# Optimization experiments

Measured on AMD Instinct MI355X. Metric: run time of the kernel, lower is better.

## Reference

```python
"""One inference step (DEPTH layers) of a hybrid chunk-causal streaming encoder.

Per layer: h = RMSNorm(x); ONE combined input projection h @ w_in whose columns are split among
  * head group A (Conformer convolution module, 512 channels): GLU -> causal depthwise conv (width 31)
    -> LayerNorm over channels -> swish
  * head group B (differential attention, 4 heads, q/k head dim 64 per map, value dim 128):
    softmax(q1 k1^T + bias) - lambda * softmax(q2 k2^T + bias) over the block-causal chunk mask,
    T5 relative-position bias (32 buckets, table shared by all layers), per-head RMSNorm * (1 - lambda_init)
  outputs concatenated over groups -> ONE output projection -> residual add;
then h2 = RMSNorm(x); PEER product-key single-neuron expert retrieval (16384 experts, 8 heads, top-16)
-> residual add. A final RMSNorm closes the trunk.

Inputs:
  x_prompt   (BATCH, SEQ, D_MODEL)            first SEQ frames of BATCH new streams (positions 0..SEQ-1)
  x_sample   (DEC_BATCH, DEC_SEQ, D_MODEL)    next frames of DEC_BATCH running streams (positions PAST_LEN..)
  cache_k    (DEPTH, DEC_BATCH, PAST_LEN, N_HEADS, 2, HEAD_DIM)  cached k1/k2 rows
  cache_v    (DEPTH, DEC_BATCH, PAST_LEN, N_HEADS, V_DIM)        cached value rows
  state_conv (DEPTH, DEC_BATCH, CONV_WIDTH-1, C_CONV)            last GLU outputs feeding the depthwise conv
  + weights.
Returns the tuple
  (y_prompt  (BATCH, SEQ, D_MODEL),
   y_sample  (DEC_BATCH, DEC_SEQ, D_MODEL),
   k_prompt  (DEPTH, BATCH, SEQ, N_HEADS, 2, HEAD_DIM),
   v_prompt  (DEPTH, BATCH, SEQ, N_HEADS, V_DIM),
   conv_prompt (DEPTH, BATCH, CONV_WIDTH-1, C_CONV),
   k_sample  (DEPTH, DEC_BATCH, DEC_SEQ, N_HEADS, 2, HEAD_DIM),
   v_sample  (DEPTH, DEC_BATCH, DEC_SEQ, N_HEADS, V_DIM),
   conv_sample (DEPTH, DEC_BATCH, CONV_WIDTH-1, C_CONV)).
"""
import math
import jax, jax.numpy as jnp
from jax import lax

D_MODEL = 1024
BATCH = 16
SEQ = 2048
DEPTH = 1
DEC_BATCH = 8
DEC_SEQ = 64
PAST_LEN = 2048

CHUNK = 64
D_MIX = D_MODEL
C_CONV = D_MIX // 2
CONV_WIDTH = 31
N_HEADS = 4
HEAD_DIM = (D_MIX - C_CONV) // (2 * N_HEADS)
V_DIM = 2 * HEAD_DIM
QK_WIDTH = N_HEADS * 2 * HEAD_DIM
ATTN_WIDTH = N_HEADS * V_DIM
D_IN = 2 * C_CONV + 2 * QK_WIDTH + ATTN_WIDTH
N_BUCKETS = 32
MAX_DISTANCE = 128
Q_BLOCK = 128
N_KEYS = 128
N_EXPERTS = N_KEYS * N_KEYS
R_HEADS = 8
TOPK = 16
D_QUERY = 256
D_HALF = D_QUERY // 2
PEER_BLOCK = 128
EPS = 1e-6
NEG = -1e30


def _lambda_init(layer):
    return 0.8 - 0.6 * math.exp(-0.3 * layer)


def _rmsnorm(x, g):
    xf = x.astype(jnp.float32)
    y = xf * lax.rsqrt(jnp.mean(xf * xf, axis=-1, keepdims=True) + EPS)
    return (y * g.astype(jnp.float32)).astype(x.dtype)


def _rel_bucket(rel):
    nb = N_BUCKETS // 2
    max_exact = nb // 2
    ret = jnp.where(rel > 0, nb, 0)
    n = jnp.abs(rel)
    nf = jnp.maximum(n, 1).astype(jnp.float32)
    large = max_exact + (jnp.log(nf / max_exact) / math.log(MAX_DISTANCE / max_exact)
                         * (nb - max_exact)).astype(jnp.int32)
    large = jnp.minimum(large, nb - 1)
    return ret + jnp.where(n < max_exact, n, large)


def _project(x, g_mix, w_in):
    B, S, _ = x.shape
    z = _rmsnorm(x, g_mix) @ w_in
    glu_in, q, k, v = jnp.split(z, [2 * C_CONV, 2 * C_CONV + QK_WIDTH, 2 * C_CONV + 2 * QK_WIDTH], axis=-1)
    a = glu_in[..., :C_CONV] * jax.nn.sigmoid(glu_in[..., C_CONV:])
    q = q.reshape(B, S, N_HEADS, 2, HEAD_DIM)
    k = k.reshape(B, S, N_HEADS, 2, HEAD_DIM)
    v = v.reshape(B, S, N_HEADS, V_DIM)
    return a, q, k, v


def _conv_branch(a, left, conv_w, conv_b, ln_g, ln_b):
    padded = jnp.concatenate([left, a], axis=1)
    y = lax.conv_general_dilated(padded, conv_w[:, None, :], window_strides=(1,), padding='VALID',
                                 dimension_numbers=('NWC', 'WIO', 'NWC'), feature_group_count=C_CONV)
    yf = (y + conv_b).astype(jnp.float32)
    mu = jnp.mean(yf, axis=-1, keepdims=True)
    var = jnp.mean((yf - mu) ** 2, axis=-1, keepdims=True)
    yn = (yf - mu) * lax.rsqrt(var + EPS) * ln_g.astype(jnp.float32) + ln_b.astype(jnp.float32)
    return jax.nn.silu(yn).astype(a.dtype), padded[:, -(CONV_WIDTH - 1):]


def _diff_attn(q, k, v, q_pos, k_pos, rel_bias, lam):
    logits = jnp.einsum('bqhmd,bkhmd->bhmqk', q, k).astype(jnp.float32) * (HEAD_DIM ** -0.5)
    bias = jnp.moveaxis(rel_bias[_rel_bucket(k_pos[None, :] - q_pos[:, None])].astype(jnp.float32), -1, 0)
    logits = logits + bias[None, :, None]
    mask = (k_pos[None, :] // CHUNK) <= (q_pos[:, None] // CHUNK)
    p = jax.nn.softmax(jnp.where(mask, logits, NEG), axis=-1)
    attn = p[:, :, 0] - lam * p[:, :, 1]
    return jnp.einsum('bhqk,bkhe->bqhe', attn.astype(v.dtype), v)


def _subln(o, g, lambda_init):
    of = o.astype(jnp.float32)
    y = of * lax.rsqrt(jnp.mean(of * of, axis=-1, keepdims=True) + EPS) * g.astype(jnp.float32)
    y = y * (1.0 - lambda_init)
    B, S = o.shape[:2]
    return y.reshape(B, S, ATTN_WIDTH).astype(o.dtype)


def _peer(h, w_query, sub_keys, peer_u, peer_v):
    B, S, D = h.shape
    T = B * S
    n_blk = -(-T // PEER_BLOCK)
    flat = jnp.pad(h.reshape(T, D), ((0, n_blk * PEER_BLOCK - T), (0, 0))).reshape(n_blk, PEER_BLOCK, D)

    def one_block(xb):
        q = (xb @ w_query).reshape(PEER_BLOCK, R_HEADS, 2, D_HALF)
        s = jnp.einsum('trpd,rpnd->trpn', q, sub_keys).astype(jnp.float32)
        s_top, i_top = lax.top_k(s, TOPK)
        cand = s_top[:, :, 0, :, None] + s_top[:, :, 1, None, :]
        cand_idx = i_top[:, :, 0, :, None] * N_KEYS + i_top[:, :, 1, None, :]
        best, pos = lax.top_k(cand.reshape(PEER_BLOCK, R_HEADS, TOPK * TOPK), TOPK)
        idx = jnp.take_along_axis(cand_idx.reshape(PEER_BLOCK, R_HEADS, TOPK * TOPK), pos, axis=-1)
        gate = jax.nn.softmax(best, axis=-1)
        act = jax.nn.gelu(jnp.einsum('trkd,td->trk', peer_u[idx], xb).astype(jnp.float32), approximate=False)
        coef = (gate * act).astype(xb.dtype)
        return jnp.einsum('trk,trkd->td', coef, peer_v[idx])

    out = lax.map(one_block, flat)
    return out.reshape(n_blk * PEER_BLOCK, D)[:T].reshape(B, S, D)


def setup_inputs(seed: int = 0) -> dict:
    key = jax.random.key(seed)
    ks = jax.random.split(key, 24)
    nrm = lambda k, shape, s: jax.random.normal(k, shape, jnp.float32) * s
    return {
        "x_prompt": nrm(ks[0], (BATCH, SEQ, D_MODEL), 1.0),
        "x_sample": nrm(ks[1], (DEC_BATCH, DEC_SEQ, D_MODEL), 1.0),
        "cache_k": nrm(ks[2], (DEPTH, DEC_BATCH, PAST_LEN, N_HEADS, 2, HEAD_DIM), 1.0),
        "cache_v": nrm(ks[3], (DEPTH, DEC_BATCH, PAST_LEN, N_HEADS, V_DIM), 1.0),
        "state_conv": nrm(ks[4], (DEPTH, DEC_BATCH, CONV_WIDTH - 1, C_CONV), 0.5),
        "g_mix": 1.0 + nrm(ks[5], (DEPTH, D_MODEL), 0.02),
        "w_in": nrm(ks[6], (DEPTH, D_MODEL, D_IN), D_MODEL ** -0.5),
        "conv_w": nrm(ks[7], (DEPTH, CONV_WIDTH, C_CONV), CONV_WIDTH ** -0.5),
        "conv_b": nrm(ks[8], (DEPTH, C_CONV), 0.02),
        "conv_ln_g": 1.0 + nrm(ks[9], (DEPTH, C_CONV), 0.02),
        "conv_ln_b": nrm(ks[10], (DEPTH, C_CONV), 0.02),
        "lambda_q1": nrm(ks[11], (DEPTH, HEAD_DIM), 0.1),
        "lambda_k1": nrm(ks[12], (DEPTH, HEAD_DIM), 0.1),
        "lambda_q2": nrm(ks[13], (DEPTH, HEAD_DIM), 0.1),
        "lambda_k2": nrm(ks[14], (DEPTH, HEAD_DIM), 0.1),
        "subln_g": 1.0 + nrm(ks[15], (DEPTH, V_DIM), 0.02),
        "rel_bias": nrm(ks[16], (N_BUCKETS, N_HEADS), 0.5),
        "w_out": nrm(ks[17], (DEPTH, D_MIX, D_MODEL), D_MIX ** -0.5),
        "g_ffn": 1.0 + nrm(ks[18], (DEPTH, D_MODEL), 0.02),
        "w_query": nrm(ks[19], (DEPTH, D_MODEL, R_HEADS * D_QUERY), D_MODEL ** -0.5),
        "sub_keys": nrm(ks[20], (DEPTH, R_HEADS, 2, N_KEYS, D_HALF), D_HALF ** -0.5),
        "peer_u": nrm(ks[21], (DEPTH, N_EXPERTS, D_MODEL), D_MODEL ** -0.5),
        "peer_v": nrm(ks[22], (DEPTH, N_EXPERTS, D_MODEL), 0.25),
        "g_final": 1.0 + nrm(ks[23], (D_MODEL,), 0.02),
    }


def reference(x_prompt, x_sample, cache_k, cache_v, state_conv, g_mix, w_in, conv_w, conv_b,
              conv_ln_g, conv_ln_b, lambda_q1, lambda_k1, lambda_q2, lambda_k2, subln_g, rel_bias,
              w_out, g_ffn, w_query, sub_keys, peer_u, peer_v, g_final):
    B, S, _ = x_prompt.shape
    Bd, Sd, _ = x_sample.shape
    past = cache_k.shape[2]
    pos_p = jnp.arange(S, dtype=jnp.int32)
    pos_s = past + jnp.arange(Sd, dtype=jnp.int32)
    pos_all = jnp.arange(past + Sd, dtype=jnp.int32)

    xp, xs = x_prompt, x_sample
    kp_l, vp_l, cp_l, ks_l, vs_l, cs_l = [], [], [], [], [], []
    for l in range(DEPTH):
        lam_init = _lambda_init(l)
        lam = (jnp.exp(jnp.sum(lambda_q1[l].astype(jnp.float32) * lambda_k1[l].astype(jnp.float32)))
               - jnp.exp(jnp.sum(lambda_q2[l].astype(jnp.float32) * lambda_k2[l].astype(jnp.float32)))
               + lam_init)

        a_p, q_p, k_p, v_p = _project(xp, g_mix[l], w_in[l])
        zero_left = jnp.zeros((B, CONV_WIDTH - 1, C_CONV), a_p.dtype)
        conv_p, tail_p = _conv_branch(a_p, zero_left, conv_w[l], conv_b[l], conv_ln_g[l], conv_ln_b[l])
        outs = []
        for start in range(0, S, Q_BLOCK):
            stop = start + Q_BLOCK
            outs.append(_diff_attn(q_p[:, start:stop], k_p[:, :stop], v_p[:, :stop],
                                   pos_p[start:stop], pos_p[:stop], rel_bias, lam))
        att_p = _subln(jnp.concatenate(outs, axis=1), subln_g[l], lam_init)
        xp = xp + jnp.concatenate([conv_p, att_p], axis=-1) @ w_out[l]
        xp = xp + _peer(_rmsnorm(xp, g_ffn[l]), w_query[l], sub_keys[l], peer_u[l], peer_v[l])

        a_s, q_s, k_s, v_s = _project(xs, g_mix[l], w_in[l])
        conv_s, tail_s = _conv_branch(a_s, state_conv[l], conv_w[l], conv_b[l], conv_ln_g[l], conv_ln_b[l])
        keys = jnp.concatenate([cache_k[l], k_s], axis=1)
        vals = jnp.concatenate([cache_v[l], v_s], axis=1)
        att_s = _subln(_diff_attn(q_s, keys, vals, pos_s, pos_all, rel_bias, lam), subln_g[l], lam_init)
        xs = xs + jnp.concatenate([conv_s, att_s], axis=-1) @ w_out[l]
        xs = xs + _peer(_rmsnorm(xs, g_ffn[l]), w_query[l], sub_keys[l], peer_u[l], peer_v[l])

        kp_l.append(k_p); vp_l.append(v_p); cp_l.append(tail_p)
        ks_l.append(k_s); vs_l.append(v_s); cs_l.append(tail_s)

    y_prompt = _rmsnorm(xp, g_final)
    y_sample = _rmsnorm(xs, g_final)
    return (y_prompt, y_sample, jnp.stack(kp_l), jnp.stack(vp_l), jnp.stack(cp_l),
            jnp.stack(ks_l), jnp.stack(vs_l), jnp.stack(cs_l))
```

## Files before the change

### kernel.hip

```cpp
#include <hip/hip_runtime.h>
#include <hip/hip_cooperative_groups.h>
#include <cstdio>
#include <cstdint>
#include <cmath>
namespace cg = cooperative_groups;
#define CE_(a, b) do { const float t_ = fmaxf(a, b); b = fminf(a, b); a = t_; } while (0)
#define SORT16_DESC(V, O) do { CE_(V[(O)+0], V[(O)+1]); CE_(V[(O)+2], V[(O)+3]); CE_(V[(O)+0], V[(O)+2]); CE_(V[(O)+1], V[(O)+3]); CE_(V[(O)+1], V[(O)+2]); CE_(V[(O)+4], V[(O)+5]); CE_(V[(O)+6], V[(O)+7]); CE_(V[(O)+4], V[(O)+6]); CE_(V[(O)+5], V[(O)+7]); CE_(V[(O)+5], V[(O)+6]); CE_(V[(O)+0], V[(O)+4]); CE_(V[(O)+2], V[(O)+6]); CE_(V[(O)+2], V[(O)+4]); CE_(V[(O)+1], V[(O)+5]); CE_(V[(O)+3], V[(O)+7]); CE_(V[(O)+3], V[(O)+5]); CE_(V[(O)+1], V[(O)+2]); CE_(V[(O)+3], V[(O)+4]); CE_(V[(O)+5], V[(O)+6]); CE_(V[(O)+8], V[(O)+9]); CE_(V[(O)+10], V[(O)+11]); CE_(V[(O)+8], V[(O)+10]); CE_(V[(O)+9], V[(O)+11]); CE_(V[(O)+9], V[(O)+10]); CE_(V[(O)+12], V[(O)+13]); CE_(V[(O)+14], V[(O)+15]); CE_(V[(O)+12], V[(O)+14]); CE_(V[(O)+13], V[(O)+15]); CE_(V[(O)+13], V[(O)+14]); CE_(V[(O)+8], V[(O)+12]); CE_(V[(O)+10], V[(O)+14]); CE_(V[(O)+10], V[(O)+12]); CE_(V[(O)+9], V[(O)+13]); CE_(V[(O)+11], V[(O)+15]); CE_(V[(O)+11], V[(O)+13]); CE_(V[(O)+9], V[(O)+10]); CE_(V[(O)+11], V[(O)+12]); CE_(V[(O)+13], V[(O)+14]); CE_(V[(O)+0], V[(O)+8]); CE_(V[(O)+4], V[(O)+12]); CE_(V[(O)+4], V[(O)+8]); CE_(V[(O)+2], V[(O)+10]); CE_(V[(O)+6], V[(O)+14]); CE_(V[(O)+6], V[(O)+10]); CE_(V[(O)+2], V[(O)+4]); CE_(V[(O)+6], V[(O)+8]); CE_(V[(O)+10], V[(O)+12]); CE_(V[(O)+1], V[(O)+9]); CE_(V[(O)+5], V[(O)+13]); CE_(V[(O)+5], V[(O)+9]); CE_(V[(O)+3], V[(O)+11]); CE_(V[(O)+7], V[(O)+15]); CE_(V[(O)+7], V[(O)+11]); CE_(V[(O)+3], V[(O)+5]); CE_(V[(O)+7], V[(O)+9]); CE_(V[(O)+11], V[(O)+13]); CE_(V[(O)+1], V[(O)+2]); CE_(V[(O)+3], V[(O)+4]); CE_(V[(O)+5], V[(O)+6]); CE_(V[(O)+7], V[(O)+8]); CE_(V[(O)+9], V[(O)+10]); CE_(V[(O)+11], V[(O)+12]); CE_(V[(O)+13], V[(O)+14]); } while (0)
#define BITONIC16_DESC(V, O) do { CE_(V[(O)+0], V[(O)+8]); CE_(V[(O)+1], V[(O)+9]); CE_(V[(O)+2], V[(O)+10]); CE_(V[(O)+3], V[(O)+11]); CE_(V[(O)+4], V[(O)+12]); CE_(V[(O)+5], V[(O)+13]); CE_(V[(O)+6], V[(O)+14]); CE_(V[(O)+7], V[(O)+15]); CE_(V[(O)+0], V[(O)+4]); CE_(V[(O)+1], V[(O)+5]); CE_(V[(O)+2], V[(O)+6]); CE_(V[(O)+3], V[(O)+7]); CE_(V[(O)+8], V[(O)+12]); CE_(V[(O)+9], V[(O)+13]); CE_(V[(O)+10], V[(O)+14]); CE_(V[(O)+11], V[(O)+15]); CE_(V[(O)+0], V[(O)+2]); CE_(V[(O)+1], V[(O)+3]); CE_(V[(O)+4], V[(O)+6]); CE_(V[(O)+5], V[(O)+7]); CE_(V[(O)+8], V[(O)+10]); CE_(V[(O)+9], V[(O)+11]); CE_(V[(O)+12], V[(O)+14]); CE_(V[(O)+13], V[(O)+15]); CE_(V[(O)+0], V[(O)+1]); CE_(V[(O)+2], V[(O)+3]); CE_(V[(O)+4], V[(O)+5]); CE_(V[(O)+6], V[(O)+7]); CE_(V[(O)+8], V[(O)+9]); CE_(V[(O)+10], V[(O)+11]); CE_(V[(O)+12], V[(O)+13]); CE_(V[(O)+14], V[(O)+15]); } while (0)
namespace pg8 {
#define PG8_LAS __attribute__((address_space(3)))
typedef unsigned short bf16_t;
typedef short bf16x8 __attribute__((ext_vector_type(8)));
typedef float f32x4 __attribute__((ext_vector_type(4)));
typedef unsigned u32x4 __attribute__((ext_vector_type(4)));
constexpr int BM = 256, BK = 64, HALF = 128, HTB = HALF * BK * 2  , STAGE_BYTES = 8 * HTB, NXCD = 8, WGM = 8;

__host__ __device__ __forceinline__ int lds_byte(int r, int c) { const int st = (r >> 4) * 2 + (c >> 5), rr = r & 15, cc = c & 31, ob = rr * 64 + cc * 2; return st * 1024 + (ob ^ (((ob >> 9) & 1) << 5)); }
__host__ __device__ __forceinline__ void stage_rc(int b, int& R, int& C) { const int st = b / 1024, sb = b % 1024, swz = sb ^ (((sb >> 9) & 1) << 5); R = (st >> 1) * 16 + swz / 64; C = (st & 1) * 32 + (swz % 64) / 2; }
__host__ __device__ __forceinline__ int perm32(int rho) { const int n = rho >> 4, i = rho & 15; return 8 * (i >> 2) + 4 * n + (i & 3); }

struct Unit { int pm, pn; };
struct Gemm { const bf16_t* A; const bf16_t* Bt; int M, N, K; };

struct StaticOrder {
// ... 199 lines not shown
constexpr size_t WS_SCU = 48 * MiB;
constexpr size_t WS_SCV = 49 * MiB;
constexpr size_t WS_KS = 80 * MiB;
constexpr size_t WS_VS = 97 * MiB;
constexpr size_t WS_H = 114 * MiB;
constexpr size_t WS_A = 179 * MiB;
constexpr size_t WS_Q = 212 * MiB;
constexpr size_t WS_QP = 114 * MiB;
constexpr size_t WS_KP = 245 * MiB;
constexpr size_t WS_VP = 277 * MiB;
constexpr size_t WS_MIX = 309 * MiB;
constexpr size_t WS_H2 = 309 * MiB;
constexpr size_t WS_TK = 375 * MiB;
constexpr size_t WS_IDX = 408 * MiB;
constexpr size_t WS_GATE = 425 * MiB;
constexpr size_t WS_PACT = 114 * MiB;
constexpr size_t WS_X3 = 114 * MiB;
constexpr size_t WS_COEF = 375 * MiB;
constexpr size_t WS_XG = 442 * MiB;
constexpr size_t WS_SSQ = 507 * MiB;
constexpr size_t WS_RSTD = 510 * MiB;
constexpr size_t WS_END = 511 * MiB;
static_assert(WS_H + (size_t)NT * 1024 * 2 <= WS_A && WS_A + (size_t)NT * 512 * 2 <= WS_Q && WS_Q + (size_t)NT * 512 * 2 <= WS_KP, "R1");
static_assert(WS_QP + (size_t)NT * 2048 * 2 <= WS_KP && WS_KP + (size_t)NP * 512 * 2 <= WS_VP && WS_VP + (size_t)NP * 512 * 2 <= WS_MIX, "ws map");
static_assert(WS_MIX + (size_t)NT * 1024 * 2 <= WS_TK && WS_TK + (size_t)NT * 256 * 4 <= WS_IDX && WS_IDX + (size_t)NT * 128 * 4 <= WS_GATE && WS_GATE + (size_t)NT * 128 * 4 <= WS_END, "ws map 2");
static_assert(WS_KS + (size_t)8 * SKV * 512 * 2 <= WS_VS && WS_VS + (size_t)8 * SKV * 512 * 2 <= WS_H, "ws map 3");

constexpr int RING_BYTES = 131072;
constexpr int BIAS_OFF = RING_BYTES;
constexpr int MISC_OFF = RING_BYTES + 5120;
constexpr int LDS_BYTES = MISC_OFF + 1024;
// ... 140 lines not shown
                        const int col = colbase + 128 * bj + 32 * wc + 8 * fq;
                        const f32x4 v0 = acc[ai][bj][m][0], v1 = acc[ai][bj][m][1];
                        if (sec == 0) { const f32x4 s0 = v0 * QSCALE, s1 = v1 * QSCALE; u32x4 w; w.x = cvt_pk_bf16(s0[0], s0[1]); w.y = cvt_pk_bf16(s0[2], s0[3]); w.z = cvt_pk_bf16(s1[0], s1[1]); w.w = cvt_pk_bf16(s1[2], s1[3]); *(u32x4*)(bdst + col) = w; }
                        else { u32x4 w; w.x = cvt_pk_bf16(v0[0], v0[1]); w.y = cvt_pk_bf16(v0[2], v0[3]); w.z = cvt_pk_bf16(v1[0], v1[1]); w.w = cvt_pk_bf16(v1[2], v1[3]); *(u32x4*)(bdst + col) = w;
                               __builtin_nontemporal_store(v0, (f32x4*)(fdst + col)); __builtin_nontemporal_store(v1, (f32x4*)(fdst + col + 4)); }
                    }
                }
        }
    }
};
struct EpiRes {
    static constexpr bool PERM = true, AFTER_DRAIN = false;
    const float* xp; const float* xs; bf16_t* xg; const float* gff; float* ssq;
    __device__ __forceinline__ void operator()(const f32x4 (&acc)[2][2][4][2], const Unit& u, int wr, int wc, int fr, int fq) const {
        const int row0 = u.pm * BM + wr * 64 + fr;
        f32x4 gg[2][2];
#pragma unroll
        for (int bj = 0; bj < 2; ++bj)
#pragma unroll
            for (int n = 0; n < 2; ++n) gg[bj][n] = *(const f32x4*)(gff + u.pn * BM + 128 * bj + 32 * wc + 8 * fq + 4 * n);
#pragma unroll
        for (int ai = 0; ai < 2; ++ai)
#pragma unroll
            for (int m = 0; m < 4; ++m) {
                const int row = row0 + ai * HALF + m * 16;
                const float* xr = row < NP ? xp + (size_t)row * DM : xs + (size_t)(row - NP) * DM;
                bf16_t* grow = xg + (size_t)row * DM;
                float sq = 0.f;
#pragma unroll
                for (int bj = 0; bj < 2; ++bj) {
                    const int col = u.pn * BM + 128 * bj + 32 * wc + 8 * fq;
                    const f32x4 v0 = *(const f32x4*)(xr + col) + acc[ai][bj][m][0], v1 = *(const f32x4*)(xr + col + 4) + acc[ai][bj][m][1];
                    const f32x4 h0 = v0 * gg[bj][0], h1 = v1 * gg[bj][1];
                    u32x4 w; w.x = cvt_pk_bf16(h0[0], h0[1]); w.y = cvt_pk_bf16(h0[2], h0[3]); w.z = cvt_pk_bf16(h1[0], h1[1]); w.w = cvt_pk_bf16(h1[2], h1[3]);
                    *(u32x4*)(grow + col) = w;
                    sq += ((v0[0] * v0[0] + v0[1] * v0[1]) + (v0[2] * v0[2] + v0[3] * v0[3])) + ((v1[0] * v1[0] + v1[1] * v1[1]) + (v1[2] * v1[2] + v1[3] * v1[3]));
                }
                sq += __shfl_xor(sq, 16); sq += __shfl_xor(sq, 32);
                if (fq == 0) ssq[(size_t)row * 16 + u.pn * 4 + wc] = sq;
            }
    }
};
}

__device__ __forceinline__ int winrow(int n) { return n < 1024 ? (256 * ((n & 511) >> 7) + 128 * (n >> 9) + (n & 127)) : n; }
template <bool WIN> __device__ __forceinline__ void transpose_item(const float* W, int K, int N, bf16_t* WT, LAS float* scr, int item, int lane) {
    const int nblk = N / 32, kb = item / nblk, nb = item % nblk, k0 = 64 * kb, n0 = 32 * nb;
#pragma unroll 8
    for (int i = 0; i < 32; ++i) { const int kk = 2 * i + (lane >> 5); scr[kk * 33 + (lane & 31)] = W[(size_t)(k0 + kk) * N + n0 + (lane & 31)]; }
    LDS_WAIT();
    const int c = lane & 7;
#pragma unroll
    for (int j = 0; j < 4; ++j) {
        const int n = (lane >> 3) + 8 * j; const LAS float* s = scr + (8 * c) * 33 + n;
        u32x4 o; o.x = cvtpk(s[0 * 33], s[1 * 33]); o.y = cvtpk(s[2 * 33], s[3 * 33]); o.z = cvtpk(s[4 * 33], s[5 * 33]); o.w = cvtpk(s[6 * 33], s[7 * 33]);
// ... 81 lines not shown
}
__device__ __forceinline__ void phase0(const Params& p, LAS unsigned char* lds, int tid, int lane, int wave) {
    const int gw = blockIdx.x * 8 + wave, NGW = gridDim.x * 8;
    LAS float* scr = (LAS float*)(lds + wave * 16384);
    bf16_t* WINT = (bf16_t*)(p.ws + WS_WINT);
    constexpr int I_IN = 16 * (DIN / 32);
    for (int it = gw; it < I_IN; it += NGW) transpose_item<true>(p.in[6], 1024, DIN, WINT, scr, it, lane);
    bf16_t* H = (bf16_t*)(p.ws + WS_H);
    for (int m = gw; m < NT; m += 2 * NGW) {
        const int m2 = m + NGW < NT ? m + NGW : m;
        const float* xr = m < NP ? p.in[0] + (size_t)m * DM : p.in[1] + (size_t)(m - NP) * DM;
        const float* xr2 = m2 < NP ? p.in[0] + (size_t)m2 * DM : p.in[1] + (size_t)(m2 - NP) * DM;
        rms_row2_bf16(xr, xr2, p.in[5], H + (size_t)m * DM, H + (size_t)m2 * DM, lane);
    }
}
__device__ __forceinline__ void prep_late(const Params& p, LAS unsigned char* lds, int tid, int lane, int wave, int rank, int nparts) {
    const int gw = rank * 8 + wave, NGW = nparts * 8;
    LAS float* scr = (LAS float*)(lds + wave * 16384);
    const size_t gt = (size_t)rank * 512 + tid, ngt = (size_t)nparts * 512;
    cvt_cache(p.in[2], (bf16_t*)(p.ws + WS_KS), gt, ngt);
    cvt_cache(p.in[3], (bf16_t*)(p.ws + WS_VS), gt, ngt);
    bf16_t* WOUTT = (bf16_t*)(p.ws + WS_WOUTT); bf16_t* WQT = (bf16_t*)(p.ws + WS_WQT);
    constexpr int I_OUT = 16 * (1024 / 32), I_Q = 16 * (2048 / 32);
    for (int it = gw; it < I_OUT + I_Q; it += NGW) {
        if (it < I_OUT) transpose_item<false>(p.in[17], 1024, 1024, WOUTT, scr, it, lane);
        else transpose_item<false>(p.in[19], 1024, 2048, WQT, scr, it - I_OUT, lane);
    }
    cvt_stream(p.in[20], (bf16_t*)(p.ws + WS_SK), (size_t)16 * 128 * 128 / 8, gt, ngt);
    for (int r = gw; r < 2 * 16384; r += NGW) {
        const int tb = r >> 14, e = r & 16383;
        if (tb) cvt_row_fp8<true>(p.in[22] + (size_t)e * DM, p.ws + WS_PV8, e, (float*)(p.ws + WS_SCV) + e, lane);
        else cvt_row_i8(p.in[21] + (size_t)e * DM, p.ws + WS_PU8, e, (float*)(p.ws + WS_SCU) + e, lane);
    }
}

namespace att {
constexpr int KPITCH = 272, VPITCH = 320;
constexpr int L_KV = 0, KV_BYTES = 64 * KPITCH + 64 * VPITCH  , L_X = 0  , L_BIAS = BIAS_OFF, L_CA = 0  , L_CW = 94 * 1024  ;
static_assert(4 * 4096 * 4 <= 2 * KV_BYTES && 2 * KV_BYTES <= L_CW && L_CW + 31 * 1024 <= RING_BYTES, "attention LDS map");

__device__ __forceinline__ int rel_bucket(int rel) {
    const int ret = rel > 0 ? 16 : 0; const int n = rel < 0 ? -rel : rel; int v;
    if (n < 8) v = n; else if (n < 12) v = 8; else if (n < 16) v = 9; else if (n < 23) v = 10; else if (n < 32) v = 11;
// ... 108 lines not shown
    if (ntiles > 2) ATT_LOAD(kA, vA, 2);
    __syncthreads();
    for (int t = 0; t < ntiles; t += 2) {
        if (t + 1 < ntiles) { ATT_STORE(kB, vB, 1); if (t + 3 < ntiles) ATT_LOAD(kB, vB, t + 3); }
        if (active && t <= cw) compute(t, 0);
        __syncthreads();
        if (t + 1 >= ntiles) break;
        if (t + 2 < ntiles) { ATT_STORE(kA, vA, 0); if (t + 4 < ntiles) ATT_LOAD(kA, vA, t + 4); }
        if (active && t + 1 <= cw) compute(t + 1, 1);
        __syncthreads();
    }
#undef ATT_LOAD
#undef ATT_STORE
    l += __shfl_xor(l, 32);
    const float inv = 1.f / l;
    LAS float* X = (LAS float*)(lds + L_X) + rg * 4096;
    if (active && map == 1) {
        const float sc = -lam * inv;
#pragma unroll
        for (int mt = 0; mt < 4; ++mt)
#pragma unroll
            for (int r = 0; r < 16; ++r) X[(mt * 16 + r) * 64 + lane] = o[mt][r] * sc;
    }
    __syncthreads();
    if (active && map == 0) {
        float ss = 0.f;
#pragma unroll
        for (int mt = 0; mt < 4; ++mt)
#pragma unroll
            for (int r = 0; r < 16; ++r) { const float v = o[mt][r] * inv + X[(mt * 16 + r) * 64 + lane]; o[mt][r] = v; ss += v * v; }
        ss += __shfl_xor(ss, 32);
        const float rsn = 0.8f / sqrtf(ss * (1.f / 128.f) + EPS);
        bf16_t* orow = MIX + (size_t)(qrow0 + 32 * rg + r32) * 1024 + 512 + h * 128;
        const float* sg = p.in[15];
#pragma unroll
        for (int mt = 0; mt < 4; ++mt)
#pragma unroll
            for (int g4 = 0; g4 < 4; ++g4) {
                const int e = 32 * mt + 8 * g4 + 4 * hi;
                const f32x4 gg = *(const f32x4*)(sg + e);
                u32x2 w; w.x = cvtpk(o[mt][4 * g4 + 0] * rsn * gg[0], o[mt][4 * g4 + 1] * rsn * gg[1]); w.y = cvtpk(o[mt][4 * g4 + 2] * rsn * gg[2], o[mt][4 * g4 + 3] * rsn * gg[3]);
                *(u32x2*)(orow + e) = w;
            }
    }
    __syncthreads();
}

__device__ __forceinline__ void unpack8(const u32x4 w, float (&f)[8]) { f[0] = bflo(w.x); f[1] = bfhi(w.x); f[2] = bflo(w.y); f[3] = bfhi(w.y); f[4] = bflo(w.z); f[5] = bfhi(w.z); f[6] = bflo(w.w); f[7] = bfhi(w.w); }
__device__ __forceinline__ void conv_unit(const Params& p, LAS unsigned char* lds, int cu, int tid, int lane, int wid) {
    const bf16_t* A = (const bf16_t*)(p.ws + WS_A);
    bf16_t* MIX = (bf16_t*)(p.ws + WS_MIX);
    const float* cb = p.in[8]; const float* lg = p.in[9]; const float* lb = p.in[10]; const float* st = p.in[4];
    const int row0 = cu * 64;
    const bool isp = row0 < NP;
    const int s0 = isp ? (row0 & 2047) : 0, rbase = row0 - s0, bd = isp ? 0 : ((row0 - NP) >> 6);
    for (int c = tid; c < 94 * 64; c += 512) {
        const int rr = c >> 6, ch = c & 63, sp = s0 - 30 + rr;
// ... 244 lines not shown

__device__ __forceinline__ float gelu_erf(float x) { return 0.5f * x * (1.f + erff(x * 0.70710678118654752f)); }
__device__ __forceinline__ void fp8x16_to_f32(const u32x4 q, float (&f)[16]) {
    const f32x2 c0 = __builtin_amdgcn_cvt_pk_f32_fp8(q.x, false), c1 = __builtin_amdgcn_cvt_pk_f32_fp8(q.x, true), c2 = __builtin_amdgcn_cvt_pk_f32_fp8(q.y, false), c3 = __builtin_amdgcn_cvt_pk_f32_fp8(q.y, true);
    const f32x2 c4 = __builtin_amdgcn_cvt_pk_f32_fp8(q.z, false), c5 = __builtin_amdgcn_cvt_pk_f32_fp8(q.z, true), c6 = __builtin_amdgcn_cvt_pk_f32_fp8(q.w, false), c7 = __builtin_amdgcn_cvt_pk_f32_fp8(q.w, true);
    f[0] = c0.x; f[1] = c0.y; f[2] = c1.x; f[3] = c1.y; f[4] = c2.x; f[5] = c2.y; f[6] = c3.x; f[7] = c3.y;
    f[8] = c4.x; f[9] = c4.y; f[10] = c5.x; f[11] = c5.y; f[12] = c6.x; f[13] = c6.y; f[14] = c7.x; f[15] = c7.y;
}
__device__ __forceinline__ void slice_group(int& x, int& gwx, int& nwx, int wave) {
    x = blockIdx.x & 7; const int nbx = ((int)gridDim.x - x + 7) >> 3; gwx = ((int)blockIdx.x >> 3) * 8 + wave; nwx = nbx * 8;
}
__device__ __forceinline__ void phase5u(const Params& p, LAS unsigned char* lds, int lane, int wave) {
    int x, gwx, nwx; slice_group(x, gwx, nwx, wave);
    const unsigned char* PU8 = p.ws + WS_PU8 + (size_t)x * 16384 * 128;
    const bf16_t* H2 = (const bf16_t*)(p.ws + WS_XG) + 128 * x;
    const int* IDX = (const int*)(p.ws + WS_IDX); float* PACT = (float*)(p.ws + WS_PACT) + (size_t)x * NT * 128;
    LAS int* l_idx = (LAS int*)(lds + wave * 512);
    const int g = lane >> 3, sub = lane & 7;
    const unsigned char* rowp = PU8 + sub * 16;
    int r_idxA = 0, r_idxB = 0;
    u32x4 hA0, hA1, hB0, hB1; hA0 = hA1 = hB0 = hB1 = (u32x4){0u, 0u, 0u, 0u};
    u32x4 qA[16], qB[16];
#define P5U_LOADIDX(T) do { if ((T) < NT) { r_idxA = IDX[(size_t)(T) * 128 + lane]; r_idxB = IDX[(size_t)(T) * 128 + 64 + lane]; } } while (0)
#define P5U_ISSUE(Q, H0, H1, T) do { if ((T) < NT) { l_idx[lane] = r_idxA; l_idx[64 + lane] = r_idxB; \
        H0 = *(const u32x4*)(H2 + (size_t)(T) * DM + 16 * sub); H1 = *(const u32x4*)(H2 + (size_t)(T) * DM + 16 * sub + 8); \
        _Pragma("unroll") for (int q_ = 0; q_ < 4; ++q_) { const u32x4 iv = *(const LAS u32x4*)(l_idx + 16 * g + 4 * q_); \
            Q[4 * q_] = *(const u32x4*)(rowp + (size_t)iv.x * 128); Q[4 * q_ + 1] = *(const u32x4*)(rowp + (size_t)iv.y * 128); \
            Q[4 * q_ + 2] = *(const u32x4*)(rowp + (size_t)iv.z * 128); Q[4 * q_ + 3] = *(const u32x4*)(rowp + (size_t)iv.w * 128); } } } while (0)
#define IDPP_ADD(v, ctrl) v += __builtin_amdgcn_update_dpp(0, v, ctrl, 0xf, 0xf, true)
#define FDPP_MAX(v, ctrl) v = fmaxf(v, __builtin_bit_cast(float, __builtin_amdgcn_update_dpp(0, __builtin_bit_cast(int, v), ctrl, 0xf, 0xf, true)))
#define P5U_COMPUTE(Q, H0, H1, T) do { \
// ... 1 lines not shown
        hf[0] = bflo(H0.x); hf[1] = bfhi(H0.x); hf[2] = bflo(H0.y); hf[3] = bfhi(H0.y); hf[4] = bflo(H0.z); hf[5] = bfhi(H0.z); hf[6] = bflo(H0.w); hf[7] = bfhi(H0.w); \
        hf[8] = bflo(H1.x); hf[9] = bfhi(H1.x); hf[10] = bflo(H1.y); hf[11] = bfhi(H1.y); hf[12] = bflo(H1.z); hf[13] = bfhi(H1.z); hf[14] = bflo(H1.w); hf[15] = bfhi(H1.w); \
        float am = 0.f; \
        _Pragma("unroll") for (int j = 0; j < 16; ++j) am = fmaxf(am, fabsf(hf[j])); \
        FDPP_MAX(am, 0xB1); FDPP_MAX(am, 0x4E); FDPP_MAX(am, 0x141);              \
        const float sh = am > 0.f ? am * (1.f / 127.f) : 1.f, ih = 1.f / sh; \
        int hq[4]; \
        _Pragma("unroll") for (int w_ = 0; w_ < 4; ++w_) { \
            const int q0 = __float2int_rn(hf[4 * w_] * ih), q1 = __float2int_rn(hf[4 * w_ + 1] * ih), q2 = __float2int_rn(hf[4 * w_ + 2] * ih), q3 = __float2int_rn(hf[4 * w_ + 3] * ih); \
            hq[w_] = (int)((unsigned)(q0 & 255) | ((unsigned)(q1 & 255) << 8) | ((unsigned)(q2 & 255) << 16) | ((unsigned)(q3 & 255) << 24)); } \
        int resA = 0, resB = 0; \
        _Pragma("unroll") for (int i = 0; i < 16; ++i) { \
            int d = __builtin_amdgcn_sdot4((int)Q[i].x, hq[0], 0, false); d = __builtin_amdgcn_sdot4((int)Q[i].y, hq[1], d, false); \
            d = __builtin_amdgcn_sdot4((int)Q[i].z, hq[2], d, false); d = __builtin_amdgcn_sdot4((int)Q[i].w, hq[3], d, false); \
            IDPP_ADD(d, 0xB1); IDPP_ADD(d, 0x4E); IDPP_ADD(d, 0x141); \
            if (i < 8) resA = (sub == i) ? d : resA; else resB = (sub == i - 8) ? d : resB; } \
        PACT[(size_t)(T) * 128 + 16 * g + sub] = (float)resA * sh; PACT[(size_t)(T) * 128 + 16 * g + 8 + sub] = (float)resB * sh; } while (0)
    int tok = gwx;
    P5U_LOADIDX(tok);
    P5U_ISSUE(qA, hA0, hA1, tok);
    P5U_LOADIDX(tok + nwx);
    for (; tok < NT; tok += 2 * nwx) {
        P5U_ISSUE(qB, hB0, hB1, tok + nwx);
        P5U_LOADIDX(tok + 2 * nwx);
        P5U_COMPUTE(qA, hA0, hA1, tok);
        if (tok + nwx >= NT) break;
        P5U_ISSUE(qA, hA0, hA1, tok + 2 * nwx);
        P5U_LOADIDX(tok + 3 * nwx);
        P5U_COMPUTE(qB, hB0, hB1, tok + nwx);
    }
#undef P5U_LOADIDX
#undef P5U_ISSUE
#undef P5U_COMPUTE
#undef IDPP_ADD
#undef FDPP_MAX
}
__device__ __forceinline__ void phase5c(const Params& p, int tid) {
    const float* PACT = (const float*)(p.ws + WS_PACT); const float* SCU = (const float*)(p.ws + WS_SCU); const float* SCV = (const float*)(p.ws + WS_SCV);
    const int* IDX = (const int*)(p.ws + WS_IDX); const float* GATE = (const float*)(p.ws + WS_GATE); float* COEF = (float*)(p.ws + WS_COEF); const float* RSTD = (const float*)(p.ws + WS_RSTD);
    const size_t n = (size_t)NT * 128, n4 = n / 4, stride = (size_t)gridDim.x * 512;
    for (size_t i0 = (size_t)blockIdx.x * 512 + tid; i0 < n4; i0 += 2 * stride) {
        f32x4 a[2], g[2]; u32x4 e[2]; f32x4 pa[2][8]; float rs[2];
#pragma unroll
        for (int u = 0; u < 2; ++u) {
            const size_t it = (i0 + u * stride < n4 ? i0 + u * stride : i0) * 4;
#pragma unroll
            for (int xx = 0; xx < 8; ++xx) pa[u][xx] = *(const f32x4*)(PACT + (size_t)xx * n + it);
            e[u] = *(const u32x4*)(IDX + it); g[u] = *(const f32x4*)(GATE + it); rs[u] = RSTD[it >> 7];
        }
        float su[2][4], sv[2][4];
#pragma unroll
        for (int u = 0; u < 2; ++u)
#pragma unroll
            for (int j = 0; j < 4; ++j) { su[u][j] = SCU[e[u][j]]; sv[u][j] = SCV[e[u][j]]; }
#pragma unroll
        for (int u = 0; u < 2; ++u) {
            a[u] = ((pa[u][0] + pa[u][1]) + (pa[u][2] + pa[u][3])) + ((pa[u][4] + pa[u][5]) + (pa[u][6] + pa[u][7]));
            f32x4 c;
#pragma unroll
            for (int j = 0; j < 4; ++j) c[j] = g[u][j] * gelu_erf(a[u][j] * (rs[u] * su[u][j])) * sv[u][j];
            if (i0 + u * stride < n4) *(f32x4*)(COEF + (i0 + u * stride) * 4) = c;
        }
// ... 91 lines not shown

#ifndef RPT_MASK
#define RPT_MASK 0
#endif
#if RPT_MASK
#define RPT(bit) for (int rpt_ = 0; rpt_ < (((RPT_MASK) >> (bit)) & 1) + 1; ++rpt_)
#else
#define RPT(bit) if (constexpr int rpt_ = 0; true)
#endif
    RPT(0) { PHASE_IDS(); phase0(p, lds, tid, lane, wave); GSYNC(); }
    RPT(1) {
        PHASE_IDS();
        pg8::Gemm g{(const bf16_t*)(p.ws + WS_H), (const bf16_t*)(p.ws + WS_WINT), NT, DIN, 1024};
        pg8::StaticOrder S; S.init(NT, DIN, G, (int)blockIdx.x);
        pg8::EpiProj E{(bf16_t*)(p.ws + WS_A), (bf16_t*)(p.ws + WS_Q), (bf16_t*)(p.ws + WS_KP), (bf16_t*)(p.ws + WS_VP), (bf16_t*)(p.ws + WS_KS), (bf16_t*)(p.ws + WS_VS), p.out};
        pg8::gemm_phase<pg8::EpiProj, pg8::StaticOrder, true, true>(lds, g, S, E);
        {
            const int nwg = (NT / 256) * (DIN / 256), rem = nwg % G, c = (int)blockIdx.x;
            if (rem == 0) prep_late(p, lds, tid, lane, wave, c, G);
            else if (c >= rem) prep_late(p, lds, tid, lane, wave, c - rem, G - rem);
        }
        GSYNC();
    }
    #ifndef P2MODE
#define P2MODE 0
#endif
    RPT(2) { PHASE_IDS(); att::phase2(p, lds, tid, lane, wave, rpt_, (((RPT_MASK) >> 2) & 1) && rpt_ == 0 ? P2MODE : 0); GSYNC(); }
    RPT(3) {
        PHASE_IDS();
        pg8::Gemm g{(const bf16_t*)(p.ws + WS_MIX), (const bf16_t*)(p.ws + WS_WOUTT), NP, 1024, 1024};
        pg8::StaticOrder S; S.init(NP, 1024, G, (int)blockIdx.x);
        pg8::EpiRes E{p.in[0], p.in[1], (bf16_t*)(p.ws + WS_XG), p.in[18], (float*)(p.ws + WS_SSQ)};
        pg8::gemm_phase<pg8::EpiRes, pg8::StaticOrder, true, true>(lds, g, S, E);
        {
            const float* xs = p.in[1]; bf16_t* go = (bf16_t*)(p.ws + WS_XG) + (size_t)NP * DM; const float* gff = p.in[18]; float* sso = (float*)(p.ws + WS_SSQ) + (size_t)NP * 16;
            mini_gemm((const bf16_t*)(p.ws + WS_MIX) + (size_t)NP * DM, (const bf16_t*)(p.ws + WS_WOUTT), 1024, lane, wave,
// ... 63 lines not shown
```

Baseline: 1.533 ms.

## Split prep work across block groups, bf16 PEER partials, prefetch residual epilogue loads

Several independent changes land together. The late weight and cache preparation is now split between two alternating groups of blocks, one running it before the input-projection GEMM and one after, so prep overlaps with GEMM work in other blocks. PEER partial activations and the differential-attention cross-map exchange in LDS move from fp32 to bf16, halving that traffic at some precision cost. The residual epilogue double-buffers its x-row loads, and the attention output store uses permlane32 swaps to write wider vectors. The PACT workspace is relocated so it no longer overlaps buffers that are still live under the new schedule.

Result: no change. 1.517 ms (-1.1%).

```diff
diff --git a/kernel.hip b/kernel.hip
--- a/kernel.hip
+++ b/kernel.hip
@@ -1,9 +1,7 @@
 #include <hip/hip_runtime.h>
-#include <hip/hip_cooperative_groups.h>
 #include <cstdio>
 #include <cstdint>
 #include <cmath>
-namespace cg = cooperative_groups;
 #define CE_(a, b) do { const float t_ = fmaxf(a, b); b = fminf(a, b); a = t_; } while (0)
 #define SORT16_DESC(V, O) do { CE_(V[(O)+0], V[(O)+1]); CE_(V[(O)+2], V[(O)+3]); CE_(V[(O)+0], V[(O)+2]); CE_(V[(O)+1], V[(O)+3]); CE_(V[(O)+1], V[(O)+2]); CE_(V[(O)+4], V[(O)+5]); CE_(V[(O)+6], V[(O)+7]); CE_(V[(O)+4], V[(O)+6]); CE_(V[(O)+5], V[(O)+7]); CE_(V[(O)+5], V[(O)+6]); CE_(V[(O)+0], V[(O)+4]); CE_(V[(O)+2], V[(O)+6]); CE_(V[(O)+2], V[(O)+4]); CE_(V[(O)+1], V[(O)+5]); CE_(V[(O)+3], V[(O)+7]); CE_(V[(O)+3], V[(O)+5]); CE_(V[(O)+1], V[(O)+2]); CE_(V[(O)+3], V[(O)+4]); CE_(V[(O)+5], V[(O)+6]); CE_(V[(O)+8], V[(O)+9]); CE_(V[(O)+10], V[(O)+11]); CE_(V[(O)+8], V[(O)+10]); CE_(V[(O)+9], V[(O)+11]); CE_(V[(O)+9], V[(O)+10]); CE_(V[(O)+12], V[(O)+13]); CE_(V[(O)+14], V[(O)+15]); CE_(V[(O)+12], V[(O)+14]); CE_(V[(O)+13], V[(O)+15]); CE_(V[(O)+13], V[(O)+14]); CE_(V[(O)+8], V[(O)+12]); CE_(V[(O)+10], V[(O)+14]); CE_(V[(O)+10], V[(O)+12]); CE_(V[(O)+9], V[(O)+13]); CE_(V[(O)+11], V[(O)+15]); CE_(V[(O)+11], V[(O)+13]); CE_(V[(O)+9], V[(O)+10]); CE_(V[(O)+11], V[(O)+12]); CE_(V[(O)+13], V[(O)+14]); CE_(V[(O)+0], V[(O)+8]); CE_(V[(O)+4], V[(O)+12]); CE_(V[(O)+4], V[(O)+8]); CE_(V[(O)+2], V[(O)+10]); CE_(V[(O)+6], V[(O)+14]); CE_(V[(O)+6], V[(O)+10]); CE_(V[(O)+2], V[(O)+4]); CE_(V[(O)+6], V[(O)+8]); CE_(V[(O)+10], V[(O)+12]); CE_(V[(O)+1], V[(O)+9]); CE_(V[(O)+5], V[(O)+13]); CE_(V[(O)+5], V[(O)+9]); CE_(V[(O)+3], V[(O)+11]); CE_(V[(O)+7], V[(O)+15]); CE_(V[(O)+7], V[(O)+11]); CE_(V[(O)+3], V[(O)+5]); CE_(V[(O)+7], V[(O)+9]); CE_(V[(O)+11], V[(O)+13]); CE_(V[(O)+1], V[(O)+2]); CE_(V[(O)+3], V[(O)+4]); CE_(V[(O)+5], V[(O)+6]); CE_(V[(O)+7], V[(O)+8]); CE_(V[(O)+9], V[(O)+10]); CE_(V[(O)+11], V[(O)+12]); CE_(V[(O)+13], V[(O)+14]); } while (0)
 #define BITONIC16_DESC(V, O) do { CE_(V[(O)+0], V[(O)+8]); CE_(V[(O)+1], V[(O)+9]); CE_(V[(O)+2], V[(O)+10]); CE_(V[(O)+3], V[(O)+11]); CE_(V[(O)+4], V[(O)+12]); CE_(V[(O)+5], V[(O)+13]); CE_(V[(O)+6], V[(O)+14]); CE_(V[(O)+7], V[(O)+15]); CE_(V[(O)+0], V[(O)+4]); CE_(V[(O)+1], V[(O)+5]); CE_(V[(O)+2], V[(O)+6]); CE_(V[(O)+3], V[(O)+7]); CE_(V[(O)+8], V[(O)+12]); CE_(V[(O)+9], V[(O)+13]); CE_(V[(O)+10], V[(O)+14]); CE_(V[(O)+11], V[(O)+15]); CE_(V[(O)+0], V[(O)+2]); CE_(V[(O)+1], V[(O)+3]); CE_(V[(O)+4], V[(O)+6]); CE_(V[(O)+5], V[(O)+7]); CE_(V[(O)+8], V[(O)+10]); CE_(V[(O)+9], V[(O)+11]); CE_(V[(O)+12], V[(O)+14]); CE_(V[(O)+13], V[(O)+15]); CE_(V[(O)+0], V[(O)+1]); CE_(V[(O)+2], V[(O)+3]); CE_(V[(O)+4], V[(O)+5]); CE_(V[(O)+6], V[(O)+7]); CE_(V[(O)+8], V[(O)+9]); CE_(V[(O)+10], V[(O)+11]); CE_(V[(O)+12], V[(O)+13]); CE_(V[(O)+14], V[(O)+15]); } while (0)
@@ -237,7 +235,7 @@
 constexpr size_t WS_TK = 375 * MiB;
 constexpr size_t WS_IDX = 408 * MiB;
 constexpr size_t WS_GATE = 425 * MiB;
-constexpr size_t WS_PACT = 114 * MiB;
+constexpr size_t WS_PACT = 180 * MiB;
 constexpr size_t WS_X3 = 114 * MiB;
 constexpr size_t WS_COEF = 375 * MiB;
 constexpr size_t WS_XG = 442 * MiB;
@@ -408,31 +406,38 @@
     const float* xp; const float* xs; bf16_t* xg; const float* gff; float* ssq;
     __device__ __forceinline__ void operator()(const f32x4 (&acc)[2][2][4][2], const Unit& u, int wr, int wc, int fr, int fq) const {
         const int row0 = u.pm * BM + wr * 64 + fr;
+        const int colb = u.pn * BM + 32 * wc + 8 * fq;
         f32x4 gg[2][2];
 #pragma unroll
         for (int bj = 0; bj < 2; ++bj)
 #pragma unroll
-            for (int n = 0; n < 2; ++n) gg[bj][n] = *(const f32x4*)(gff + u.pn * BM + 128 * bj + 32 * wc + 8 * fq + 4 * n);
-#pragma unroll
-        for (int ai = 0; ai < 2; ++ai)
-#pragma unroll
-            for (int m = 0; m < 4; ++m) {
-                const int row = row0 + ai * HALF + m * 16;
-                const float* xr = row < NP ? xp + (size_t)row * DM : xs + (size_t)(row - NP) * DM;
-                bf16_t* grow = xg + (size_t)row * DM;
-                float sq = 0.f;
-#pragma unroll
-                for (int bj = 0; bj < 2; ++bj) {
-                    const int col = u.pn * BM + 128 * bj + 32 * wc + 8 * fq;
-                    const f32x4 v0 = *(const f32x4*)(xr + col) + acc[ai][bj][m][0], v1 = *(const f32x4*)(xr + col + 4) + acc[ai][bj][m][1];
-                    const f32x4 h0 = v0 * gg[bj][0], h1 = v1 * gg[bj][1];
-                    u32x4 w; w.x = cvt_pk_bf16(h0[0], h0[1]); w.y = cvt_pk_bf16(h0[2], h0[3]); w.z = cvt_pk_bf16(h1[0], h1[1]); w.w = cvt_pk_bf16(h1[2], h1[3]);
-                    *(u32x4*)(grow + col) = w;
-                    sq += ((v0[0] * v0[0] + v0[1] * v0[1]) + (v0[2] * v0[2] + v0[3] * v0[3])) + ((v1[0] * v1[0] + v1[1] * v1[1]) + (v1[2] * v1[2] + v1[3] * v1[3]));
-                }
-                sq += __shfl_xor(sq, 16); sq += __shfl_xor(sq, 32);
-                if (fq == 0) ssq[(size_t)row * 16 + u.pn * 4 + wc] = sq;
+            for (int n = 0; n < 2; ++n) gg[bj][n] = *(const f32x4*)(gff + colb + 128 * bj + 4 * n);
+        f32x4 xq[2][2][2];
+#define EPR_LOAD(SLOT, I) do { const int row_ = row0 + ((I) >> 2) * HALF + ((I) & 3) * 16; const float* xr_ = row_ < NP ? xp + (size_t)row_ * DM : xs + (size_t)(row_ - NP) * DM; \
+            _Pragma("unroll") for (int bj_ = 0; bj_ < 2; ++bj_) { xq[SLOT][bj_][0] = *(const f32x4*)(xr_ + colb + 128 * bj_); xq[SLOT][bj_][1] = *(const f32x4*)(xr_ + colb + 128 * bj_ + 4); } } while (0)
+        EPR_LOAD(0, 0); EPR_LOAD(1, 1);
+#pragma unroll
+        for (int i = 0; i < 8; ++i) {
+            const int ai = i >> 2, m = i & 3;
+            const int row = row0 + ai * HALF + m * 16;
+            bf16_t* grow = xg + (size_t)row * DM;
+            f32x4 v[2][2];
+#pragma unroll
+            for (int bj = 0; bj < 2; ++bj) { v[bj][0] = xq[i & 1][bj][0] + acc[ai][bj][m][0]; v[bj][1] = xq[i & 1][bj][1] + acc[ai][bj][m][1]; }
+            if (i + 2 < 8) EPR_LOAD(i & 1, i + 2);
+            float sq = 0.f;
+#pragma unroll
+            for (int bj = 0; bj < 2; ++bj) {
+                const f32x4 v0 = v[bj][0], v1 = v[bj][1];
+                const f32x4 h0 = v0 * gg[bj][0], h1 = v1 * gg[bj][1];
+                u32x4 w; w.x = cvt_pk_bf16(h0[0], h0[1]); w.y = cvt_pk_bf16(h0[2], h0[3]); w.z = cvt_pk_bf16(h1[0], h1[1]); w.w = cvt_pk_bf16(h1[2], h1[3]);
+                *(u32x4*)(grow + colb + 128 * bj) = w;
+                sq += ((v0[0] * v0[0] + v0[1] * v0[1]) + (v0[2] * v0[2] + v0[3] * v0[3])) + ((v1[0] * v1[0] + v1[1] * v1[1]) + (v1[2] * v1[2] + v1[3] * v1[3]));
             }
+            sq += __shfl_xor(sq, 16); sq += __shfl_xor(sq, 32);
+            if (fq == 0) ssq[(size_t)row * 16 + u.pn * 4 + wc] = sq;
+        }
+#undef EPR_LOAD
     }
 };
 }
@@ -544,10 +549,11 @@
         rms_row2_bf16(xr, xr2, p.in[5], H + (size_t)m * DM, H + (size_t)m2 * DM, lane);
     }
 }
-__device__ __forceinline__ void prep_late(const Params& p, LAS unsigned char* lds, int tid, int lane, int wave, int rank, int nparts) {
+__device__ __forceinline__ void prep_late(const Params& p, LAS unsigned char* lds, int tid, int lane, int wave, int rank, int nparts, int which) {
     const int gw = rank * 8 + wave, NGW = nparts * 8;
     LAS float* scr = (LAS float*)(lds + wave * 16384);
     const size_t gt = (size_t)rank * 512 + tid, ngt = (size_t)nparts * 512;
+    if (which & 2) {
     cvt_cache(p.in[2], (bf16_t*)(p.ws + WS_KS), gt, ngt);
     cvt_cache(p.in[3], (bf16_t*)(p.ws + WS_VS), gt, ngt);
     bf16_t* WOUTT = (bf16_t*)(p.ws + WS_WOUTT); bf16_t* WQT = (bf16_t*)(p.ws + WS_WQT);
@@ -557,6 +563,8 @@
         else transpose_item<false>(p.in[19], 1024, 2048, WQT, scr, it - I_OUT, lane);
     }
     cvt_stream(p.in[20], (bf16_t*)(p.ws + WS_SK), (size_t)16 * 128 * 128 / 8, gt, ngt);
+    }
+    if (which & 1)
     for (int r = gw; r < 2 * 16384; r += NGW) {
         const int tb = r >> 14, e = r & 16383;
         if (tb) cvt_row_fp8<true>(p.in[22] + (size_t)e * DM, p.ws + WS_PV8, e, (float*)(p.ws + WS_SCV) + e, lane);
@@ -695,13 +703,13 @@
 #undef ATT_STORE
     l += __shfl_xor(l, 32);
     const float inv = 1.f / l;
-    LAS float* X = (LAS float*)(lds + L_X) + rg * 4096;
+    LAS unsigned* X = (LAS unsigned*)(lds + L_X) + rg * 2048;
     if (active && map == 1) {
         const float sc = -lam * inv;
 #pragma unroll
         for (int mt = 0; mt < 4; ++mt)
 #pragma unroll
-            for (int r = 0; r < 16; ++r) X[(mt * 16 + r) * 64 + lane] = o[mt][r] * sc;
+            for (int r = 0; r < 16; r += 2) X[(mt * 8 + (r >> 1)) * 64 + lane] = cvtpk(o[mt][r] * sc, o[mt][r + 1] * sc);
     }
     __syncthreads();
     if (active && map == 0) {
@@ -709,7 +717,8 @@
 #pragma unroll
         for (int mt = 0; mt < 4; ++mt)
 #pragma unroll
-            for (int r = 0; r < 16; ++r) { const float v = o[mt][r] * inv + X[(mt * 16 + r) * 64 + lane]; o[mt][r] = v; ss += v * v; }
+            for (int r = 0; r < 16; r += 2) { const unsigned xw = X[(mt * 8 + (r >> 1)) * 64 + lane];
+                const float v0 = o[mt][r] * inv + bflo(xw), v1 = o[mt][r + 1] * inv + bfhi(xw); o[mt][r] = v0; o[mt][r + 1] = v1; ss += v0 * v0 + v1 * v1; }
         ss += __shfl_xor(ss, 32);
         const float rsn = 0.8f / sqrtf(ss * (1.f / 128.f) + EPS);
         bf16_t* orow = MIX + (size_t)(qrow0 + 32 * rg + r32) * 1024 + 512 + h * 128;
@@ -717,11 +726,14 @@
 #pragma unroll
         for (int mt = 0; mt < 4; ++mt)
 #pragma unroll
-            for (int g4 = 0; g4 < 4; ++g4) {
-                const int e = 32 * mt + 8 * g4 + 4 * hi;
-                const f32x4 gg = *(const f32x4*)(sg + e);
-                u32x2 w; w.x = cvtpk(o[mt][4 * g4 + 0] * rsn * gg[0], o[mt][4 * g4 + 1] * rsn * gg[1]); w.y = cvtpk(o[mt][4 * g4 + 2] * rsn * gg[2], o[mt][4 * g4 + 3] * rsn * gg[3]);
-                *(u32x2*)(orow + e) = w;
+            for (int jp = 0; jp < 2; ++jp) {
+                const int e0 = 32 * mt + 16 * jp + 4 * hi;
+                const f32x4 ga = *(const f32x4*)(sg + e0), gb = *(const f32x4*)(sg + e0 + 8);
+                const int ra = 8 * jp, rb = 8 * jp + 4;
+                const unsigned ex = cvtpk(o[mt][ra + 0] * rsn * ga[0], o[mt][ra + 1] * rsn * ga[1]), ey = cvtpk(o[mt][ra + 2] * rsn * ga[2], o[mt][ra + 3] * rsn * ga[3]);
+                const unsigned ox = cvtpk(o[mt][rb + 0] * rsn * gb[0], o[mt][rb + 1] * rsn * gb[1]), oy = cvtpk(o[mt][rb + 2] * rsn * gb[2], o[mt][rb + 3] * rsn * gb[3]);
+                const auto sx = __builtin_amdgcn_permlane32_swap(ex, ox, false, false), sy = __builtin_amdgcn_permlane32_swap(ey, oy, false, false);
+                *(u32x4*)(orow + 32 * mt + 16 * jp + 8 * hi) = (u32x4){(unsigned)sx[0], (unsigned)sy[0], (unsigned)sx[1], (unsigned)sy[1]};
             }
     }
     __syncthreads();
@@ -996,7 +1008,7 @@
     int x, gwx, nwx; slice_group(x, gwx, nwx, wave);
     const unsigned char* PU8 = p.ws + WS_PU8 + (size_t)x * 16384 * 128;
     const bf16_t* H2 = (const bf16_t*)(p.ws + WS_XG) + 128 * x;
-    const int* IDX = (const int*)(p.ws + WS_IDX); float* PACT = (float*)(p.ws + WS_PACT) + (size_t)x * NT * 128;
+    const int* IDX = (const int*)(p.ws + WS_IDX); bf16_t* PACT = (bf16_t*)(p.ws + WS_PACT) + (size_t)x * NT * 128;
     LAS int* l_idx = (LAS int*)(lds + wave * 512);
     const int g = lane >> 3, sub = lane & 7;
     const unsigned char* rowp = PU8 + sub * 16;
@@ -1028,8 +1040,8 @@
             int d = __builtin_amdgcn_sdot4((int)Q[i].x, hq[0], 0, false); d = __builtin_amdgcn_sdot4((int)Q[i].y, hq[1], d, false); \
             d = __builtin_amdgcn_sdot4((int)Q[i].z, hq[2], d, false); d = __builtin_amdgcn_sdot4((int)Q[i].w, hq[3], d, false); \
             IDPP_ADD(d, 0xB1); IDPP_ADD(d, 0x4E); IDPP_ADD(d, 0x141); \
-            if (i < 8) resA = (sub == i) ? d : resA; else resB = (sub == i - 8) ? d : resB; } \
-        PACT[(size_t)(T) * 128 + 16 * g + sub] = (float)resA * sh; PACT[(size_t)(T) * 128 + 16 * g + 8 + sub] = (float)resB * sh; } while (0)
+            if ((i & 1) == 0) resA = (sub == (i >> 1)) ? d : resA; else resB = (sub == (i >> 1)) ? d : resB; } \
+        *(unsigned*)(PACT + (size_t)(T) * 128 + 16 * g + 2 * sub) = cvtpk((float)resA * sh, (float)resB * sh); } while (0)
     int tok = gwx;
     P5U_LOADIDX(tok);
     P5U_ISSUE(qA, hA0, hA1, tok);
@@ -1050,7 +1062,7 @@
 #undef FDPP_MAX
 }
 __device__ __forceinline__ void phase5c(const Params& p, int tid) {
-    const float* PACT = (const float*)(p.ws + WS_PACT); const float* SCU = (const float*)(p.ws + WS_SCU); const float* SCV = (const float*)(p.ws + WS_SCV);
+    const bf16_t* PACT = (const bf16_t*)(p.ws + WS_PACT); const float* SCU = (const float*)(p.ws + WS_SCU); const float* SCV = (const float*)(p.ws + WS_SCV);
     const int* IDX = (const int*)(p.ws + WS_IDX); const float* GATE = (const float*)(p.ws + WS_GATE); float* COEF = (float*)(p.ws + WS_COEF); const float* RSTD = (const float*)(p.ws + WS_RSTD);
     const size_t n = (size_t)NT * 128, n4 = n / 4, stride = (size_t)gridDim.x * 512;
     for (size_t i0 = (size_t)blockIdx.x * 512 + tid; i0 < n4; i0 += 2 * stride) {
@@ -1059,7 +1071,7 @@
         for (int u = 0; u < 2; ++u) {
             const size_t it = (i0 + u * stride < n4 ? i0 + u * stride : i0) * 4;
 #pragma unroll
-            for (int xx = 0; xx < 8; ++xx) pa[u][xx] = *(const f32x4*)(PACT + (size_t)xx * n + it);
+            for (int xx = 0; xx < 8; ++xx) { const u32x2 w2 = *(const u32x2*)(PACT + (size_t)xx * n + it); pa[u][xx] = (f32x4){bflo(w2.x), bfhi(w2.x), bflo(w2.y), bfhi(w2.y)}; }
             e[u] = *(const u32x4*)(IDX + it); g[u] = *(const f32x4*)(GATE + it); rs[u] = RSTD[it >> 7];
         }
         float su[2][4], sv[2][4];
@@ -1181,12 +1193,16 @@
         pg8::Gemm g{(const bf16_t*)(p.ws + WS_H), (const bf16_t*)(p.ws + WS_WINT), NT, DIN, 1024};
         pg8::StaticOrder S; S.init(NT, DIN, G, (int)blockIdx.x);
         pg8::EpiProj E{(bf16_t*)(p.ws + WS_A), (bf16_t*)(p.ws + WS_Q), (bf16_t*)(p.ws + WS_KP), (bf16_t*)(p.ws + WS_VP), (bf16_t*)(p.ws + WS_KS), (bf16_t*)(p.ws + WS_VS), p.out};
+        const int nwg1 = (NT / 256) * (DIN / 256), rem1 = nwg1 % G, c1 = (int)blockIdx.x;
+        const bool has_extra = rem1 != 0 && c1 < rem1;
+        const bool grpA = ((c1 >> 3) & 1) == 0;
+        auto cnt_even = [](int b) { return (b >> 4) * 8 + ((((b >> 3) & 1) == 0) ? (b & 7) : 8); };
+        const int lo = rem1;
+        const int nA = cnt_even(G) - cnt_even(lo), nB = (G - lo) - nA;
+        const int rA = cnt_even(c1) - cnt_even(lo), rB = (c1 - lo) - rA;
+        if (!has_extra && grpA && nA > 0) prep_late(p, lds, tid, lane, wave, rA, nA, nB > 0 ? 1 : 3);
         pg8::gemm_phase<pg8::EpiProj, pg8::StaticOrder, true, true>(lds, g, S, E);
-        {
-            const int nwg = (NT / 256) * (DIN / 256), rem = nwg % G, c = (int)blockIdx.x;
-            if (rem == 0) prep_late(p, lds, tid, lane, wave, c, G);
-            else if (c >= rem) prep_late(p, lds, tid, lane, wave, c - rem, G - rem);
-        }
+        if (!has_extra && !grpA && nB > 0) prep_late(p, lds, tid, lane, wave, rB, nB, nA > 0 ? 2 : 3);
         GSYNC();
     }
     #ifndef P2MODE
```
